# Performance work log

Hardware: AMD Instinct MI355X
Metric: run time of the kernel (lower is better)

Reference implementation:

```python
"""Hybrid streaming-encoder trunk (parallel head groups, DeepNorm post-LN).

Inputs:
  x        (BATCH, SEQ, D_MODEL) float32 residual-stream input (embedded frames)
  ln0_g/b  (D_MODEL,)  entry LayerNorm
  w_in     (DEPTH, D_MODEL, IN_COLS) single combined input projection, columns
           [q | k | v | z_attn | B | C | h | z_conv], each of width GROUP_W
  rel_bias (DEPTH, ATT_HEADS, 2*MAX_REL+1) learned clipped relative-position bias
  conv_w   (DEPTH, CONV_WIDTH, GROUP_W) depthwise causal conv taps
  conv_b   (DEPTH, GROUP_W) conv bias
  w_out    (DEPTH, MIX_W, D_MODEL) single output projection (DeepNorm-scaled init)
  ln_g/b   (DEPTH, D_MODEL) post-LayerNorm per layer
Output: (BATCH, SEQ, D_MODEL)

Per layer: h = W_out[ silu(z_a) * ChunkAttn(q,k,v) ; silu(z_c) * (B * conv3(C * h)) ]
           x <- LayerNorm(alpha * x + h)
"""
import math
import jax, jax.numpy as jnp
from jax import lax
import numpy as np

D_MODEL = 1024
BATCH = 32
SEQ = 2048
DEPTH = 1

CHUNK = 64
LEFT_CHUNKS = 8
BAND = (LEFT_CHUNKS + 1) * CHUNK
MIX_W = D_MODEL
GROUP_W = MIX_W // 2
ATT_HEADS = 8
HEAD_DIM = GROUP_W // ATT_HEADS
CONV_WIDTH = 3
MAX_REL = 128
IN_COLS = 8 * GROUP_W
LN_EPS = 1e-5
ALPHA = (2.0 * DEPTH) ** 0.25
BETA = (8.0 * DEPTH) ** -0.25


def layer_norm(x, g, b):
    xf = x.astype(jnp.float32)
    mu = jnp.mean(xf, axis=-1, keepdims=True)
    var = jnp.mean(jnp.square(xf - mu), axis=-1, keepdims=True)
    y = (xf - mu) * lax.rsqrt(var + LN_EPS)
    return (y * g.astype(jnp.float32) + b.astype(jnp.float32)).astype(x.dtype)


def chunk_attention(q, k, v, rel_bias):
    """q,k,v: (B, S, H, Dh). Each chunk attends to itself and LEFT_CHUNKS previous chunks."""
    bsz, seq, nh, dh = q.shape
    n_chunks = seq // CHUNK
    scale = 1.0 / math.sqrt(dh)
    qi = np.arange(CHUNK)[:, None] + LEFT_CHUNKS * CHUNK
    kj = np.arange(BAND)[None, :]
    rel_idx = np.clip(qi - kj, -MAX_REL, MAX_REL) + MAX_REL
    bias = rel_bias.astype(jnp.float32)[:, rel_idx]
    pad = ((0, 0), (LEFT_CHUNKS * CHUNK, 0), (0, 0), (0, 0))
    kp = jnp.pad(k, pad)
    vp = jnp.pad(v, pad)
    qc = q.reshape(bsz, n_chunks, CHUNK, nh, dh).transpose(1, 0, 2, 3, 4)
    band_off = jnp.arange(BAND) - LEFT_CHUNKS * CHUNK

    def one_chunk(args):
        c, qb = args
        start = c * CHUNK
        kb = lax.dynamic_slice_in_dim(kp, start, BAND, axis=1)
        vb = lax.dynamic_slice_in_dim(vp, start, BAND, axis=1)
        s = jnp.einsum('bqhd,bkhd->bhqk', qb, kb).astype(jnp.float32) * scale + bias[None]
        valid = (start + band_off) >= 0
        s = jnp.where(valid[None, None, None, :], s, jnp.float32(-1e30))
        p = jax.nn.softmax(s, axis=-1).astype(vb.dtype)
        return jnp.einsum('bhqk,bkhd->bqhd', p, vb)

    out = lax.map(one_chunk, (jnp.arange(n_chunks), qc))
    return out.transpose(1, 0, 2, 3, 4).reshape(bsz, seq, nh * dh)


def short_gated_conv(bg, cg, h, conv_w, conv_b):
    """y = B * causal_depthwise_conv3(C * h); all (B, S, GROUP_W)."""
    u = cg * h
    up = jnp.pad(u, ((0, 0), (CONV_WIDTH - 1, 0), (0, 0)))
    seq = u.shape[1]
    conv = conv_b + sum(conv_w[i] * up[:, i:i + seq] for i in range(CONV_WIDTH))
    return bg * conv


def mixer_layer(x, w_in, rel_bias, conv_w, conv_b, w_out):
    bsz, seq, _ = x.shape
    proj = jnp.einsum('bsd,de->bse', x, w_in)
    q, k, v, z_a, bg, cg, h, z_c = jnp.split(proj, 8, axis=-1)
    heads = lambda t: t.reshape(bsz, seq, ATT_HEADS, HEAD_DIM)
    y_att = chunk_attention(heads(q), heads(k), heads(v), rel_bias) * jax.nn.silu(z_a)
    y_conv = short_gated_conv(bg, cg, h, conv_w, conv_b) * jax.nn.silu(z_c)
    y = jnp.concatenate([y_att, y_conv], axis=-1)
    return jnp.einsum('bse,ed->bsd', y, w_out)


def setup_inputs(seed: int = 0) -> dict:
    key = jax.random.key(seed)
    ks = jax.random.split(key, 12)
    f32 = jnp.float32
    x = jax.random.normal(ks[0], (BATCH, SEQ, D_MODEL), f32)
    ln0_g = 1.0 + 0.01 * jax.random.normal(ks[1], (D_MODEL,), f32)
    ln0_b = 0.01 * jax.random.normal(ks[2], (D_MODEL,), f32)
    w_in = jax.random.normal(ks[3], (DEPTH, D_MODEL, IN_COLS), f32) * D_MODEL ** -0.5
    rel_bias = 0.1 * jax.random.normal(ks[4], (DEPTH, ATT_HEADS, 2 * MAX_REL + 1), f32)
    conv_w = jax.random.normal(ks[5], (DEPTH, CONV_WIDTH, GROUP_W), f32) * CONV_WIDTH ** -0.5
    conv_b = 0.01 * jax.random.normal(ks[6], (DEPTH, GROUP_W), f32)
    w_out = jax.random.normal(ks[7], (DEPTH, MIX_W, D_MODEL), f32) * (MIX_W ** -0.5) * BETA
    ln_g = 1.0 + 0.01 * jax.random.normal(ks[8], (DEPTH, D_MODEL), f32)
    ln_b = 0.01 * jax.random.normal(ks[9], (DEPTH, D_MODEL), f32)
    return {"x": x, "ln0_g": ln0_g, "ln0_b": ln0_b, "w_in": w_in, "rel_bias": rel_bias,
            "conv_w": conv_w, "conv_b": conv_b, "w_out": w_out, "ln_g": ln_g, "ln_b": ln_b}


def reference(x, ln0_g, ln0_b, w_in, rel_bias, conv_w, conv_b, w_out, ln_g, ln_b):
    x = layer_norm(x, ln0_g, ln0_b)
    for l in range(DEPTH):
        h = mixer_layer(x, w_in[l], rel_bias[l], conv_w[l], conv_b[l], w_out[l])
        x = layer_norm(ALPHA * x + h, ln_g[l], ln_b[l])
    return x
```

## Files before the change

kernel.hip:

```cpp
#include <hip/hip_runtime.h>
#include <hip/hip_cooperative_groups.h>
#include <cstdio>
#include <cstdint>
namespace cg = cooperative_groups;
namespace pg8 {
#define PG8_LAS __attribute__((address_space(3)))
typedef unsigned short bf16_t;
typedef short bf16x8 __attribute__((ext_vector_type(8)));
typedef float f32x4 __attribute__((ext_vector_type(4)));
typedef unsigned u32x4 __attribute__((ext_vector_type(4)));
constexpr int BM = 256, BK = 64, HALF = 128, HTB = HALF * BK * 2  , STAGE_BYTES = 8 * HTB, NXCD = 8, WGM = 8;

__host__ __device__ __forceinline__ int lds_byte(int r, int c) { const int st = (r >> 4) * 2 + (c >> 5), rr = r & 15, cc = c & 31, ob = rr * 64 + cc * 2; return st * 1024 + (ob ^ (((ob >> 9) & 1) << 5)); }
__host__ __device__ __forceinline__ void stage_rc(int b, int& R, int& C) { const int st = b / 1024, sb = b % 1024, swz = sb ^ (((sb >> 9) & 1) << 5); R = (st >> 1) * 16 + swz / 64; C = (st & 1) * 32 + (swz % 64) / 2; }
__host__ __device__ __forceinline__ int perm32(int rho) { const int n = rho >> 4, i = rho & 15; return 8 * (i >> 2) + 4 * n + (i & 3); }

struct Unit { int pm, pn; };
struct Gemm { const bf16_t* A; const bf16_t* Bt; int M, N, K; };

struct StaticOrder {
    int nM, nN, nwg, G, c;
    __host__ __device__ void init(int M, int N, int G_, int c_) { nM = M / BM; nN = N / BM; nwg = nM * nN; G = G_; c = c_; }
    __host__ __device__ bool next(int i, Unit& u) const {
        const long L = (long)i * G + c; if (L >= nwg) return false;
        int wgid = (int)L; { const int q = nwg / NXCD, r = nwg % NXCD, xcd = wgid % NXCD, off = wgid / NXCD; wgid = (xcd < r ? xcd * (q + 1) : r * (q + 1) + (xcd - r) * q) + off; }
        const int nig = WGM * nN, gid = wgid / nig, fm = gid * WGM, gsz = (nM - fm) < WGM ? (nM - fm) : WGM;
        u.pm = fm + ((wgid % nig) % gsz); u.pn = (wgid % nig) / gsz; return true;
    }
    __device__ __forceinline__ void a_ready(const Unit&) const {}
    __device__ __forceinline__ void done(const Unit&) const {}
};

__device__ __forceinline__ unsigned cvt_pk_bf16(float lo, float hi) { unsigned r; asm volatile("v_cvt_pk_bf16_f32 %0, %1, %2" : "=v"(r) : "v"(lo), "v"(hi)); return r; }
typedef float f32x2 __attribute__((ext_vector_type(2)));
__device__ __forceinline__ f32x2 gelu_pk(f32x2 v) {
    const f32x2 av = __builtin_elementwise_abs(v), d = av * 0.2316418882f + 1.0f;
    f32x2 t; t.x = __builtin_amdgcn_rcpf(d.x); t.y = __builtin_amdgcn_rcpf(d.y);
    f32x2 q = t * 0.5307027145f + (-0.7265760135f); q = q * t + 0.7107068705f; q = q * t + (-0.142248368f); q = q * t + 0.127414796f; q = q * t;
    const f32x2 s = (v * v) * (-0.72134752044f);
    f32x2 e; e.x = __builtin_amdgcn_exp2f(s.x); e.y = __builtin_amdgcn_exp2f(s.y);
    const f32x2 m = v * (q * e), r = v - m;
    f32x2 o; o.x = v.x < 0.f ? m.x : r.x; o.y = v.y < 0.f ? m.y : r.y; return o;
}

template <int ACT  > struct EpiBf16 {
    static constexpr bool PERM = true, AFTER_DRAIN = false; static_assert(ACT == 0 || ACT == 1, "EpiBf16: ACT is 0 (none) or 1 (gelu_pk)");
    bf16_t* O; int ldc; const float* bias; int split_cols; size_t split_stride; float scale0;
    __device__ __forceinline__ void operator()(const f32x4 (&acc)[2][2][4][2], const Unit& u, int wr, int wc, int fr, int fq) const {
        const int row0 = u.pm * BM + wr * 64 + fr; int colt = u.pn * BM; bf16_t* base = O;
        float sc = 1.f; if (split_cols) { const int t = colt / split_cols; base += (size_t)t * split_stride; colt -= t * split_cols; if (t == 0) sc = scale0; }
        const int col0 = colt + wc * 32 + 8 * fq, bcol0 = u.pn * BM + wc * 32 + 8 * fq;
        f32x4 bv[2][2];
#pragma unroll
        for (int bj = 0; bj < 2; ++bj)
#pragma unroll
            for (int n = 0; n < 2; ++n) bv[bj][n] = bias ? *(const f32x4*)(bias + bcol0 + bj * HALF + 4 * n) : (f32x4){0.f, 0.f, 0.f, 0.f};
#pragma unroll
        for (int ai = 0; ai < 2; ++ai)
#pragma unroll
            for (int m = 0; m < 4; ++m) { bf16_t* rowp = base + (size_t)(row0 + ai * HALF + m * 16) * ldc + col0;
#pragma unroll
                for (int bj = 0; bj < 2; ++bj) { f32x4 v0 = acc[ai][bj][m][0] + bv[bj][0], v1 = acc[ai][bj][m][1] + bv[bj][1];
                    if (ACT == 1) { f32x2 a = gelu_pk((f32x2){v0[0], v0[1]}), b = gelu_pk((f32x2){v0[2], v0[3]}), c = gelu_pk((f32x2){v1[0], v1[1]}), d = gelu_pk((f32x2){v1[2], v1[3]});
                        v0 = (f32x4){a.x, a.y, b.x, b.y}; v1 = (f32x4){c.x, c.y, d.x, d.y}; }
                    v0 = v0 * sc; v1 = v1 * sc; u32x4 w; w.x = cvt_pk_bf16(v0[0], v0[1]); w.y = cvt_pk_bf16(v0[2], v0[3]); w.z = cvt_pk_bf16(v1[0], v1[1]); w.w = cvt_pk_bf16(v1[2], v1[3]);
                    *(u32x4*)(rowp + bj * HALF) = w; } }
    }
};
__device__ __forceinline__ float bf_lo(unsigned u) { return __uint_as_float(u << 16); }
__device__ __forceinline__ float bf_hi(unsigned u) { return __uint_as_float(u & 0xffff0000u); }
struct EpiRes {
    static constexpr bool PERM = true, AFTER_DRAIN = false;
    float* out; const bf16_t* xn; int ldc; float alpha;
    __device__ __forceinline__ void operator()(const f32x4 (&acc)[2][2][4][2], const Unit& u, int wr, int wc, int fr, int fq) const {
        const int row0 = u.pm * BM + wr * 64 + fr, col0 = u.pn * BM + wc * 32 + 8 * fq;
#pragma unroll
        for (int ai = 0; ai < 2; ++ai)
#pragma unroll
            for (int m = 0; m < 4; ++m) { const size_t off = (size_t)(row0 + ai * HALF + m * 16) * ldc + col0;
#pragma unroll
                for (int bj = 0; bj < 2; ++bj) { const u32x4 xv = *(const u32x4*)(xn + off + bj * HALF);
                    const f32x4 a0 = (f32x4){bf_lo(xv.x), bf_hi(xv.x), bf_lo(xv.y), bf_hi(xv.y)}, a1 = (f32x4){bf_lo(xv.z), bf_hi(xv.z), bf_lo(xv.w), bf_hi(xv.w)};
                    *(f32x4*)(out + off + bj * HALF) = acc[ai][bj][m][0] + a0 * alpha;
                    *(f32x4*)(out + off + bj * HALF + 4) = acc[ai][bj][m][1] + a1 * alpha; } }
    }
};
struct PanelOrder {
    int nM, G, c;
    __device__ bool next(int i, Unit& u) const { const int panel = c + (i >> 2) * G; if (panel >= nM) return false; u.pm = panel; u.pn = i & 3; return true; }
    __device__ __forceinline__ void a_ready(const Unit&) const {}
    __device__ __forceinline__ void done(const Unit&) const {}
};
template <class Epi, class Sched, bool ALIGN_EPI = false, bool SP2 = false>
__device__ __forceinline__ void gemm_phase(PG8_LAS unsigned char* lds, const Gemm g, const Sched& S, const Epi& E) {
    const int tid = threadIdx.x, wid = __builtin_amdgcn_readfirstlane(tid >> 6), lane = tid & 63, wr = wid >> 2, wc = wid & 3, fr = lane & 15, fq = lane >> 4;
    const int K = g.K, nt = K / BK;
    unsigned voffA[2], voffB[2];
#pragma unroll
    for (int i = 0; i < 2; ++i) { int R, C; stage_rc(tid * 16 + i * 8192, R, C); const int Rb = Epi::PERM ? ((R & ~31) + perm32(R & 31)) : R;
        voffA[i] = (unsigned)(R * K + C) * 2u; voffB[i] = (unsigned)(Rb * K + C) * 2u; }
    const size_t kstep = (size_t)(BK * 2);
    const size_t hstep = (size_t)HALF * K * 2;
    const size_t tstep = 2 * hstep;
    const unsigned ldsw = (unsigned)wid * 1024u;
    const int aoff = lds_byte(wr * 64 + fr, fq * 8), boff = lds_byte(wc * 32 + fr, fq * 8);
#define PG8_SA(b, h) (((b) * 2 + (h)) * HTB)
#define PG8_SB(b, h) ((4 + (b) * 2 + (h)) * HTB)
#define PG8_STAGE(bufoff, gbase, voff) do { _Pragma("unroll") for (int _i = 0; _i < 2; ++_i) \
        __builtin_amdgcn_global_load_lds((const unsigned*)((const char*)(gbase) + (voff)[_i]), (PG8_LAS unsigned*)(lds + (bufoff) + ldsw + _i * 8192), 16, 0, 0); } while (0)
#define PG8_LDA(dst, b, h) do { _Pragma("unroll") for (int m = 0; m < 4; ++m) _Pragma("unroll") for (int k = 0; k < 2; ++k) dst[m][k] = *(const PG8_LAS bf16x8*)(lds + PG8_SA(b, h) + aoff + m * 2048 + k * 1024); } while (0)
#define PG8_LDB(dst, b, h) do { _Pragma("unroll") for (int n = 0; n < 2; ++n) _Pragma("unroll") for (int k = 0; k < 2; ++k) dst[n][k] = *(const PG8_LAS bf16x8*)(lds + PG8_SB(b, h) + boff + n * 2048 + k * 1024); } while (0)
#define PG8_MMA(ai, bj, At, Bt) do { __builtin_amdgcn_s_setprio(1); _Pragma("unroll") for (int m = 0; m < 4; ++m) _Pragma("unroll") for (int n = 0; n < 2; ++n) _Pragma("unroll") for (int k = 0; k < 2; ++k) \
        acc[ai][bj][m][n] = __builtin_amdgcn_mfma_f32_16x16x32_bf16(Bt[n][k], At[m][k], acc[ai][bj][m][n], 0, 0, 0); __builtin_amdgcn_s_setprio(0); } while (0)
#define PG8_WAIT_V(n) asm volatile("s_waitcnt vmcnt(" #n ")" ::: "memory")
#define PG8_WAIT_L(n) asm volatile("s_waitcnt lgkmcnt(" #n ")" ::: "memory")
#define PG8_BAR __builtin_amdgcn_s_barrier()
#define PG8_SCHED __builtin_amdgcn_sched_barrier(0)
    Unit cur, nxt; int ui = 0;
    if (!S.next(0, cur)) return;
    f32x4 acc[2][2][4][2];
#pragma unroll
    for (int a = 0; a < 2; ++a)
#pragma unroll
        for (int b = 0; b < 2; ++b)
#pragma unroll
            for (int m = 0; m < 4; ++m)
#pragma unroll
                for (int n = 0; n < 2; ++n) acc[a][b][m][n] = (f32x4){0.f, 0.f, 0.f, 0.f};
    bf16x8 At[4][2], B0[2][2], B1[2][2];
    const char* cA = (const char*)g.A + (size_t)cur.pm * tstep; const char* cB = (const char*)g.Bt + (size_t)cur.pn * tstep;
    S.a_ready(cur);
    if constexpr (SP2) {
        PG8_STAGE(PG8_SB(0, 0), cB, voffB); PG8_STAGE(PG8_SB(0, 1), cB + hstep, voffB); PG8_STAGE(PG8_SA(0, 0), cA, voffA); PG8_STAGE(PG8_SA(0, 1), cA + hstep, voffA);
        if (wr == 1) PG8_BAR;
        PG8_WAIT_V(2); PG8_BAR;
        PG8_STAGE(PG8_SB(1, 0), cB + kstep, voffB); PG8_STAGE(PG8_SA(1, 0), cA + kstep, voffA); PG8_STAGE(PG8_SB(1, 1), cB + hstep + kstep, voffB);
        PG8_WAIT_V(6); PG8_BAR;
    } else {
        PG8_STAGE(PG8_SB(0, 0), cB, voffB); PG8_STAGE(PG8_SA(0, 0), cA, voffA); PG8_STAGE(PG8_SB(0, 1), cB + hstep, voffB); PG8_STAGE(PG8_SA(0, 1), cA + hstep, voffA);
        if (wr == 1) PG8_BAR;
        PG8_WAIT_V(4); PG8_BAR;
        PG8_STAGE(PG8_SB(1, 0), cB + kstep, voffB); PG8_STAGE(PG8_SA(1, 0), cA + kstep, voffA); PG8_STAGE(PG8_SB(1, 1), cB + hstep + kstep, voffB);
        PG8_WAIT_V(6); PG8_BAR;
    }
    for (;;) {
        const bool has_next = S.next(ui + 1, nxt);
        const char* nA = has_next ? (const char*)g.A + (size_t)nxt.pm * tstep : cA; const char* nB = has_next ? (const char*)g.Bt + (size_t)nxt.pn * tstep : cB;
        for (int t = 0; t < nt; t += 2) {
            const bool last = (t == nt - 2);
            const char* a1 = cA + (size_t)(t + 1) * kstep;
            const char* a2 = last ? nA : cA + (size_t)(t + 2) * kstep; const char* b2 = last ? nB : cB + (size_t)(t + 2) * kstep;
            const char* a3 = a2 + kstep; const char* b3 = b2 + kstep;
            if (last && has_next) S.a_ready(nxt);
            if constexpr (SP2) {
            PG8_LDB(B0, 0, 0); PG8_LDB(B1, 0, 1); PG8_SCHED; PG8_LDA(At, 0, 0); PG8_STAGE(PG8_SA(1, 1), a1 + hstep, voffA);
            PG8_WAIT_V(8); PG8_WAIT_L(0); PG8_BAR; PG8_MMA(0, 0, At, B0); PG8_MMA(0, 1, At, B1); PG8_BAR; PG8_SCHED;
            PG8_LDA(At, 0, 1); PG8_STAGE(PG8_SB(0, 0), b2, voffB); PG8_STAGE(PG8_SB(0, 1), b2 + hstep, voffB); PG8_STAGE(PG8_SA(0, 0), a2, voffA);
            PG8_WAIT_V(8); PG8_WAIT_L(0); PG8_BAR; PG8_MMA(1, 0, At, B0); PG8_MMA(1, 1, At, B1); PG8_BAR; PG8_SCHED;
            PG8_LDB(B0, 1, 0); PG8_LDB(B1, 1, 1); PG8_SCHED; PG8_LDA(At, 1, 0); PG8_STAGE(PG8_SA(0, 1), a2 + hstep, voffA);
            PG8_WAIT_V(8); PG8_WAIT_L(0); PG8_BAR; PG8_MMA(0, 0, At, B0); PG8_MMA(0, 1, At, B1); PG8_BAR; PG8_SCHED;
            PG8_LDA(At, 1, 1); PG8_STAGE(PG8_SB(1, 0), b3, voffB); PG8_STAGE(PG8_SB(1, 1), b3 + hstep, voffB); PG8_STAGE(PG8_SA(1, 0), a3, voffA);
            PG8_WAIT_V(8); PG8_WAIT_L(0); PG8_BAR; PG8_MMA(1, 0, At, B0); PG8_MMA(1, 1, At, B1); PG8_BAR; PG8_SCHED;
            } else {
            PG8_LDB(B0, 0, 0); PG8_SCHED; PG8_LDA(At, 0, 0); PG8_STAGE(PG8_SA(1, 1), a1 + hstep, voffA);
            PG8_WAIT_L(8); PG8_BAR; PG8_WAIT_L(0); PG8_MMA(0, 0, At, B0); PG8_BAR; PG8_SCHED;
            PG8_LDB(B1, 0, 1); PG8_STAGE(PG8_SB(0, 0), b2, voffB);
            PG8_BAR; PG8_WAIT_L(0); PG8_MMA(0, 1, At, B1); PG8_BAR;
            PG8_LDA(At, 0, 1); PG8_STAGE(PG8_SA(0, 0), a2, voffA);
            PG8_BAR; PG8_WAIT_L(0); PG8_MMA(1, 0, At, B0); PG8_BAR; PG8_SCHED;
            PG8_STAGE(PG8_SB(0, 1), b2 + hstep, voffB);
            PG8_WAIT_V(6); PG8_BAR; PG8_MMA(1, 1, At, B1); PG8_BAR;
            PG8_LDB(B0, 1, 0); PG8_SCHED; PG8_LDA(At, 1, 0); PG8_STAGE(PG8_SA(0, 1), a2 + hstep, voffA);
            PG8_WAIT_L(8); PG8_BAR; PG8_WAIT_L(0); PG8_MMA(0, 0, At, B0); PG8_BAR; PG8_SCHED;
            PG8_LDB(B1, 1, 1); PG8_STAGE(PG8_SB(1, 0), b3, voffB);
            PG8_BAR; PG8_WAIT_L(0); PG8_MMA(0, 1, At, B1); PG8_BAR;
            PG8_LDA(At, 1, 1); PG8_STAGE(PG8_SA(1, 0), a3, voffA);
            PG8_BAR; PG8_WAIT_L(0); PG8_MMA(1, 0, At, B0); PG8_BAR; PG8_SCHED;
            PG8_STAGE(PG8_SB(1, 1), b3 + hstep, voffB);
            PG8_WAIT_V(6); PG8_BAR; PG8_MMA(1, 1, At, B1); PG8_BAR;
            }
        }
        if constexpr (ALIGN_EPI) { if (wr == 0) PG8_BAR; }
        if constexpr (!Epi::AFTER_DRAIN) { E(acc, cur, wr, wc, fr, fq); S.done(cur); }
        if (!has_next) break;
#pragma unroll
        for (int a = 0; a < 2; ++a)
#pragma unroll
            for (int b = 0; b < 2; ++b)
#pragma unroll
                for (int m = 0; m < 4; ++m)
#pragma unroll
                    for (int n = 0; n < 2; ++n) acc[a][b][m][n] = (f32x4){0.f, 0.f, 0.f, 0.f};
        cur = nxt; cA = nA; cB = nB; ++ui;
        if constexpr (ALIGN_EPI) { if (wr == 1) PG8_BAR; }
    }
    PG8_WAIT_V(0);
    if constexpr (!ALIGN_EPI) { if (wr == 0) PG8_BAR; }
    PG8_BAR;
    if constexpr (Epi::AFTER_DRAIN) { E.fused(acc, cur, wr, wc, fr, fq, lds, wid, lane); S.done(cur); }
#undef PG8_SA
#undef PG8_SB
#undef PG8_STAGE
#undef PG8_LDA
#undef PG8_LDB
#undef PG8_MMA
#undef PG8_WAIT_V
#undef PG8_WAIT_L
#undef PG8_BAR
#undef PG8_SCHED
}
}

constexpr int NB = 32, SEQ = 2048, DM = 1024, MROWS = NB * SEQ;
constexpr int GW = 512, NHEAD = 8, HD = 64, CHUNK = 64, LEFTC = 8;
constexpr int LDP = 3584;
constexpr int COL_Q = 0, COL_K = 512, COL_ZA = 1024, COL_B = 1536, COL_C = 2048, COL_H = 2560, COL_ZC = 3072;
constexpr int LDV = MROWS;
constexpr float LN_EPS = 1e-5f;
constexpr float ALPHA = 1.189207115002721f;
constexpr float LOG2E = 1.4426950408889634f;
constexpr int TABN = 320;

constexpr size_t MiB = 1u << 20;
constexpr size_t WS_W1T = 0, WS_WVT = 8 * MiB, WS_W2T = 10 * MiB, WS_XN = 16 * MiB, WS_PROJ = 144 * MiB, WS_VT = 592 * MiB, WS_Y = 656 * MiB, WS_END = 784 * MiB;

constexpr int NWAVES = 8;
constexpr int RING_BYTES = 131072, MISC_OFF = RING_BYTES, LDS_BYTES = 147456;

#define LAS __attribute__((address_space(3)))
typedef unsigned short bf16;
typedef unsigned v4u __attribute__((ext_vector_type(4)));
typedef unsigned v2u __attribute__((ext_vector_type(2)));
typedef float f32x4 __attribute__((ext_vector_type(4)));
typedef float f32x16 __attribute__((ext_vector_type(16)));
typedef short bf16x8 __attribute__((ext_vector_type(8)));
typedef float f32x2_t __attribute__((ext_vector_type(2)));
typedef __bf16 bf16x2_t __attribute__((ext_vector_type(2)));

__device__ __forceinline__ unsigned cvtpk(float lo, float hi) { f32x2_t v = {lo, hi}; bf16x2_t b = __builtin_convertvector(v, bf16x2_t); return __builtin_bit_cast(unsigned, b); }
__device__ __forceinline__ float bflo(unsigned u) { return __uint_as_float(u << 16); }
__device__ __forceinline__ float bfhi(unsigned u) { return __uint_as_float(u & 0xffff0000u); }
__device__ __forceinline__ float silu_f(float z) { return z * __builtin_amdgcn_rcpf(1.0f + __builtin_amdgcn_exp2f(-z * LOG2E)); }
__device__ __forceinline__ float wave_sum(float v) {
#pragma unroll
    for (int o = 1; o < 64; o <<= 1) v += __shfl_xor(v, o);
    return v;
}

__device__ __forceinline__ void p0_transpose_item(const float* W, int K, int N, bf16* dst  , LAS float* scr, int k0, int n0, int lane) {
#pragma unroll 8
    for (int i = 0; i < 32; ++i) { const int kk = 2 * i + (lane >> 5); scr[kk * 33 + (lane & 31)] = W[(size_t)(k0 + kk) * N + n0 + (lane & 31)]; }
    asm volatile("s_waitcnt lgkmcnt(0)" ::: "memory");
    const int c = lane & 7;
#pragma unroll
    for (int j = 0; j < 4; ++j) { const int n = (lane >> 3) + 8 * j; const LAS float* s = scr + (8 * c) * 33 + n;
        v4u o; o.x = cvtpk(s[0 * 33], s[1 * 33]); o.y = cvtpk(s[2 * 33], s[3 * 33]); o.z = cvtpk(s[4 * 33], s[5 * 33]); o.w = cvtpk(s[6 * 33], s[7 * 33]);
        *(v4u*)(dst + (size_t)n * K + k0 + 8 * c) = o; }
    asm volatile("s_waitcnt lgkmcnt(0)" ::: "memory");
}
__device__ __forceinline__ void ln_row_to_bf16(const float* xrow, const float* g, const float* bt, bf16* orow, int lane) {
    const f32x4* xr = (const f32x4*)xrow + lane;
    f32x4 v[4]; float s = 0.f;
#pragma unroll
    for (int j = 0; j < 4; ++j) { v[j] = xr[64 * j]; s += (v[j].x + v[j].y) + (v[j].z + v[j].w); }
    const float mean = wave_sum(s) * (1.f / DM); float s2 = 0.f;
#pragma unroll
    for (int j = 0; j < 4; ++j) { v[j] = v[j] - mean; s2 += (v[j].x * v[j].x + v[j].y * v[j].y) + (v[j].z * v[j].z + v[j].w * v[j].w); }
    const float rstd = 1.f / sqrtf(wave_sum(s2) * (1.f / DM) + LN_EPS);
    v2u* o8 = (v2u*)orow + lane;
#pragma unroll
    for (int j = 0; j < 4; ++j) { const f32x4 gg = ((const f32x4*)g)[lane + 64 * j], bb = ((const f32x4*)bt)[lane + 64 * j]; const f32x4 y = v[j] * rstd * gg + bb;
        v2u w; w.x = cvtpk(y.x, y.y); w.y = cvtpk(y.z, y.w); o8[64 * j] = w; }
}
__device__ __forceinline__ void ln_row_inplace(float* row, const float* g, const float* bt, int lane) {
    f32x4* xr = (f32x4*)row + lane;
    f32x4 v[4]; float s = 0.f;
#pragma unroll
    for (int j = 0; j < 4; ++j) { v[j] = xr[64 * j]; s += (v[j].x + v[j].y) + (v[j].z + v[j].w); }
    const float mean = wave_sum(s) * (1.f / DM); float s2 = 0.f;
#pragma unroll
    for (int j = 0; j < 4; ++j) { v[j] = v[j] - mean; s2 += (v[j].x * v[j].x + v[j].y * v[j].y) + (v[j].z * v[j].z + v[j].w * v[j].w); }
    const float rstd = 1.f / sqrtf(wave_sum(s2) * (1.f / DM) + LN_EPS);
#pragma unroll
    for (int j = 0; j < 4; ++j) { const f32x4 gg = ((const f32x4*)g)[lane + 64 * j], bb = ((const f32x4*)bt)[lane + 64 * j]; xr[64 * j] = v[j] * rstd * gg + bb; }
}

#define MFMA32(a, b, c) __builtin_amdgcn_mfma_f32_32x32x16_bf16((a), (b), (c), 0, 0, 0)
#ifndef NQB
#define NQB 1
#endif
__device__ __forceinline__ void attn_unit(int b, int h, int c, int qoff, const bf16* __restrict__ PJ, const bf16* __restrict__ VT, bf16* __restrict__ Y, const LAS float* tab, int lane) {
    const int q32 = lane & 31, hi = lane >> 5;
    const int pk = (q32 & 0x13) | ((q32 & 4) << 1) | ((q32 & 8) >> 1);
    const size_t row0 = (size_t)b * SEQ + (size_t)c * CHUNK + qoff;
    bf16x8 qf[NQB][4];
#pragma unroll
    for (int qb = 0; qb < NQB; ++qb)
#pragma unroll
        for (int d0 = 0; d0 < 4; ++d0) qf[qb][d0] = *(const bf16x8*)(PJ + (row0 + qb * 32 + q32) * LDP + COL_Q + h * HD + d0 * 16 + hi * 8);
    f32x16 o[NQB][2];
#pragma unroll
    for (int i = 0; i < NQB; ++i)
#pragma unroll
        for (int j = 0; j < 2; ++j)
#pragma unroll
            for (int r = 0; r < 16; ++r) o[i][j][r] = 0.f;
    float mref[NQB], lsum[NQB];
#pragma unroll
    for (int i = 0; i < NQB; ++i) { mref[i] = 0.f; lsum[i] = 0.f; }
    const int t0 = c >= LEFTC ? c - LEFTC : 0;
    const int nblk = 2 * (c - t0 + 1);
    const bf16* kp = PJ + ((size_t)b * SEQ + (size_t)t0 * CHUNK + pk) * LDP + COL_K + h * HD + hi * 8;
    const bf16* vp = VT + (size_t)(h * HD + q32) * LDV + (size_t)b * SEQ + (size_t)t0 * CHUNK + hi * 8;
    const float SC = 0.125f * LOG2E;
    const float cbias = tab[TABN - 1];
    bf16x8 kA[4], vA[2][2], kB[4];
#define LOADK(KF, blk) do { \
    _Pragma("unroll") for (int d0 = 0; d0 < 4; ++d0) KF[d0] = *(const bf16x8*)(kp + (size_t)(blk) * 32 * LDP + d0 * 16); } while (0)
#define LOADV(VF, blk) do { \
    _Pragma("unroll") for (int db = 0; db < 2; ++db) _Pragma("unroll") for (int s_ = 0; s_ < 2; ++s_) VF[db][s_] = *(const bf16x8*)(vp + (size_t)db * 32 * LDV + (blk) * 32 + s_ * 16); } while (0)
#define BLOCK(KF, VF, blk, KB, FIRST) do { \
    const int delta_ = c - (t0 + ((blk) >> 1)); \
    f32x16 s_[NQB]; \
    _Pragma("unroll") for (int qb = 0; qb < NQB; ++qb) { \
        _Pragma("unroll") for (int r = 0; r < 16; ++r) s_[qb][r] = 0.f; \
        _Pragma("unroll") for (int d0 = 0; d0 < 4; ++d0) s_[qb] = MFMA32(KF[d0], qf[qb][d0], s_[qb]); } \
    if (delta_ >= 3) { \
        _Pragma("unroll") for (int qb = 0; qb < NQB; ++qb) _Pragma("unroll") for (int r = 0; r < 16; ++r) s_[qb][r] = s_[qb][r] * SC + cbias; \
    } else { \
        _Pragma("unroll") for (int qb = 0; qb < NQB; ++qb) { const LAS float* tb_ = tab + (128 + 64 * delta_ + qoff + qb * 32 + q32 - (KB) * 32 - 8 * hi); \
            _Pragma("unroll") for (int r = 0; r < 16; ++r) s_[qb][r] = s_[qb][r] * SC + tb_[-(16 * (r >> 3) + (r & 7))]; } \
    } \
    bf16x8 pf_[NQB][2]; \
    _Pragma("unroll") for (int qb = 0; qb < NQB; ++qb) { \
        float rm_ = fmaxf(s_[qb][0], s_[qb][1]); \
        _Pragma("unroll") for (int r = 2; r < 16; ++r) rm_ = fmaxf(rm_, s_[qb][r]); \
        rm_ = fmaxf(rm_, __shfl_xor(rm_, 32)); \
        if (FIRST) { mref[qb] = rm_; } \
        else { const float dl_ = rm_ - mref[qb]; \
            if (__any(dl_ > 8.f)) { const float d_ = dl_ > 8.f ? dl_ : 0.f; mref[qb] += d_; const float f_ = __builtin_amdgcn_exp2f(-d_); lsum[qb] *= f_; \
                _Pragma("unroll") for (int r = 0; r < 16; ++r) { o[qb][0][r] *= f_; o[qb][1][r] *= f_; } } } \
        float ps_ = 0.f; \
        _Pragma("unroll") for (int r = 0; r < 16; ++r) { s_[qb][r] = __builtin_amdgcn_exp2f(s_[qb][r] - mref[qb]); ps_ += s_[qb][r]; } \
        lsum[qb] += ps_; \
        _Pragma("unroll") for (int sl = 0; sl < 2; ++sl) { v4u w_; w_.x = cvtpk(s_[qb][8 * sl + 0], s_[qb][8 * sl + 1]); w_.y = cvtpk(s_[qb][8 * sl + 2], s_[qb][8 * sl + 3]); \
            w_.z = cvtpk(s_[qb][8 * sl + 4], s_[qb][8 * sl + 5]); w_.w = cvtpk(s_[qb][8 * sl + 6], s_[qb][8 * sl + 7]); pf_[qb][sl] = __builtin_bit_cast(bf16x8, w_); } } \
    _Pragma("unroll") for (int qb = 0; qb < NQB; ++qb) _Pragma("unroll") for (int db = 0; db < 2; ++db) _Pragma("unroll") for (int sl = 0; sl < 2; ++sl) \
        o[qb][db] = MFMA32(VF[db][sl], pf_[qb][sl], o[qb][db]); } while (0)

    LOADK(kA, 0);
    for (int j = 0; j < nblk; j += 2) {
        LOADV(vA, j); LOADK(kB, j + 1);
        if (j == 0) { BLOCK(kA, vA, j, 0, true); } else { BLOCK(kA, vA, j, 0, false); }
        LOADV(vA, j + 1); if (j + 2 < nblk) LOADK(kA, j + 2);
        BLOCK(kB, vA, j + 1, 1, false);
    }
#undef LOADK
#undef LOADV
#undef BLOCK
#pragma unroll
    for (int qb = 0; qb < NQB; ++qb) {
        const float lt = lsum[qb] + __shfl_xor(lsum[qb], 32);
        const float inv = 1.0f / lt;
        const size_t row = row0 + qb * 32 + q32;
#pragma unroll
        for (int db = 0; db < 2; ++db)
#pragma unroll
            for (int g = 0; g < 4; ++g) {
                const int d = db * 32 + 8 * g + 4 * hi;
                const v2u z = *(const v2u*)(PJ + row * LDP + COL_ZA + h * HD + d);
                const float y0 = o[qb][db][4 * g + 0] * inv * silu_f(bflo(z.x)), y1 = o[qb][db][4 * g + 1] * inv * silu_f(bfhi(z.x));
                const float y2 = o[qb][db][4 * g + 2] * inv * silu_f(bflo(z.y)), y3 = o[qb][db][4 * g + 3] * inv * silu_f(bfhi(z.y));
                v2u w; w.x = cvtpk(y0, y1); w.y = cvtpk(y2, y3);
                *(v2u*)(Y + row * DM + h * HD + d) = w;
            }
    }
}

__device__ __forceinline__ void unpack8(const v4u v, float (&f)[8]) { f[0] = bflo(v.x); f[1] = bfhi(v.x); f[2] = bflo(v.y); f[3] = bfhi(v.y); f[4] = bflo(v.z); f[5] = bfhi(v.z); f[6] = bflo(v.w); f[7] = bfhi(v.w); }
__device__ __forceinline__ void conv_strip(size_t tok0, int ntok, bool seq_start, const bf16* __restrict__ PJ, bf16* __restrict__ Y, const float* __restrict__ cw, const float* __restrict__ cbv, int lane) {
    const int ch0 = lane * 8;
    float w0[8], w1[8], w2[8], bb[8], u1[8], u2[8];
#pragma unroll
    for (int e = 0; e < 8; ++e) { w0[e] = cw[ch0 + e]; w1[e] = cw[GW + ch0 + e]; w2[e] = cw[2 * GW + ch0 + e]; bb[e] = cbv[ch0 + e]; u1[e] = 0.f; u2[e] = 0.f; }
    if (!seq_start) {
        float c1[8], h1[8], c2[8], h2[8];
        unpack8(*(const v4u*)(PJ + (tok0 - 1) * LDP + COL_C + ch0), c1); unpack8(*(const v4u*)(PJ + (tok0 - 1) * LDP + COL_H + ch0), h1);
        unpack8(*(const v4u*)(PJ + (tok0 - 2) * LDP + COL_C + ch0), c2); unpack8(*(const v4u*)(PJ + (tok0 - 2) * LDP + COL_H + ch0), h2);
#pragma unroll
        for (int e = 0; e < 8; ++e) { u1[e] = c1[e] * h1[e]; u2[e] = c2[e] * h2[e]; }
    }
#pragma unroll 4
    for (int t = 0; t < ntok; ++t) {
        const bf16* pr = PJ + (tok0 + t) * LDP + ch0;
        float bv[8], cv[8], hv[8], zv[8], y[8];
        unpack8(*(const v4u*)(pr + COL_B), bv); unpack8(*(const v4u*)(pr + COL_C), cv); unpack8(*(const v4u*)(pr + COL_H), hv); unpack8(*(const v4u*)(pr + COL_ZC), zv);
#pragma unroll
        for (int e = 0; e < 8; ++e) { const float u0 = cv[e] * hv[e]; const float cvv = bb[e] + w0[e] * u2[e] + w1[e] * u1[e] + w2[e] * u0; y[e] = bv[e] * cvv * silu_f(zv[e]); u2[e] = u1[e]; u1[e] = u0; }
        v4u w; w.x = cvtpk(y[0], y[1]); w.y = cvtpk(y[2], y[3]); w.z = cvtpk(y[4], y[5]); w.w = cvtpk(y[6], y[7]);
        *(v4u*)(Y + (tok0 + t) * DM + GW + ch0) = w;
    }
}

#ifndef SKIP_ATTN
#define ATTN_CALL { const int uu = (int)u; if (NQB == 2) attn_unit(b, h, 31 - uu, 0, PJ, VT, Y, tab + h * TABN, lane); else attn_unit(b, h, 31 - (uu >> 1), (uu & 1) * 32, PJ, VT, Y, tab + h * TABN, lane); }
#else
#define ATTN_CALL
#endif
#ifndef SKIP_CONV
#define CONV_CALL const size_t tok0 = (size_t)bh * 256 + (size_t)(u - NATT) * 32; conv_strip(tok0, 32, (tok0 % SEQ) == 0, PJ, Y, a.convw, a.convb, lane);
#else
#define CONV_CALL
#endif
struct Args { const float* x; const float* ln0g; const float* ln0b; const float* win; const float* relb; const float* convw; const float* convb; const float* wout; const float* lng; const float* lnb;
              float* out; unsigned char* ws; int ph_lo, ph_hi; };
#ifndef MK_NLAUNCH
#define MK_NLAUNCH 1
#endif
constexpr int NPHASE = 4;
constexpr unsigned NATT = (NQB == 2) ? 32u : 64u;

#ifndef LB2
#define LB2 2
#endif
__global__ void __launch_bounds__(NWAVES * 64, LB2) fwd_megakernel(Args a) {
    extern __shared__ __attribute__((aligned(16))) unsigned char lds_raw[];
    LAS unsigned char* lds = (LAS unsigned char*)lds_raw;
    volatile LAS unsigned* MISC = (volatile LAS unsigned*)(lds + MISC_OFF);
    cg::grid_group grid = cg::this_grid();
    const int tid = threadIdx.x, lane = tid & 63, wave = __builtin_amdgcn_readfirstlane(tid >> 6);
    const int G = gridDim.x, bx = blockIdx.x;
    unsigned char* ws = a.ws;
    bf16* W1T = (bf16*)(ws + WS_W1T); bf16* WVT = (bf16*)(ws + WS_WVT); bf16* W2T = (bf16*)(ws + WS_W2T);
    bf16* XN = (bf16*)(ws + WS_XN); bf16* PJ = (bf16*)(ws + WS_PROJ); bf16* VT = (bf16*)(ws + WS_VT); bf16* Y = (bf16*)(ws + WS_Y);
    if (tid < 64) MISC[tid] = 0u;
    __syncthreads();
    const int lo = a.ph_lo, hi = a.ph_hi;
#ifdef ONLY_P2
#define IN(k) ((k) == 2 && lo <= 2)
#else
#define IN(k) (lo <= (k) && (k) < hi)
#endif
#define SEAM(k) do { if (IN(k) && IN((k) + 1)) grid.sync(); } while (0)

    if (IN(0)) {
        LAS float* scr = (LAS float*)(lds + wave * 16384);
        const int gw = bx * NWAVES + wave, NGW = G * NWAVES;
        constexpr int I_IN = (DM / 64) * (4096 / 32), I_OUT = (DM / 64) * (DM / 32);
        for (int it = gw; it < I_IN + I_OUT; it += NGW) {
            if (it < I_IN) { const int kb = it / 128, nb = it % 128, n0 = nb * 32, grp = n0 / GW, within = n0 % GW;
                bf16* dst = (grp == 2) ? (WVT + (size_t)within * DM) : (W1T + (size_t)((grp < 2 ? grp : grp - 1) * GW + within) * DM);
                p0_transpose_item(a.win, DM, 4096, dst, scr, kb * 64, n0, lane); }
            else { const int r = it - I_IN, kb = r / 32, nb = r % 32; p0_transpose_item(a.wout, DM, DM, W2T + (size_t)(nb * 32) * DM, scr, kb * 64, nb * 32, lane); }
        }
        for (int m = gw; m < MROWS; m += NGW) ln_row_to_bf16(a.x + (size_t)m * DM, a.ln0g, a.ln0b, XN + (size_t)m * DM, lane);
    }
    SEAM(0);

    if (IN(1)) {
        { pg8::Gemm g{XN, W1T, MROWS, LDP, DM}; pg8::StaticOrder S; S.init(MROWS, LDP, G, bx);
          pg8::EpiBf16<0> E{PJ, LDP, nullptr, 0, 0, 1.f};
          pg8::gemm_phase<pg8::EpiBf16<0>, pg8::StaticOrder, true, true>(lds, g, S, E); }
        { pg8::Gemm g{WVT, XN, GW, MROWS, DM}; pg8::StaticOrder S; S.init(GW, MROWS, G, bx);
          pg8::EpiBf16<0> E{VT, LDV, nullptr, 0, 0, 1.f};
          pg8::gemm_phase<pg8::EpiBf16<0>, pg8::StaticOrder, true, true>(lds, g, S, E); }
    }
    SEAM(1);

    if (IN(2)) {
        LAS float* tab = (LAS float*)lds;
        for (int i = tid; i < NHEAD * TABN; i += NWAVES * 64) { const int hh = i / TABN, j = i % TABN; tab[i] = a.relb[hh * 257 + (j < 256 ? j : 256)] * LOG2E; }
        __syncthreads();
        int iter = 0;
        for (int bh = bx; bh < NB * NHEAD; bh += G, ++iter) {
            const int b = bh >> 3, h = bh & 7;
            for (;;) {
                unsigned u = 0;
                if (lane == 0) u = __hip_atomic_fetch_add((LAS unsigned*)&MISC[16 + (iter & 15)], 1u, __ATOMIC_RELAXED, __HIP_MEMORY_SCOPE_WORKGROUP);
                u = __builtin_amdgcn_readfirstlane(u);
                if (u >= NATT + 8u) break;
                if (u < NATT) { ATTN_CALL }
                else { CONV_CALL }
            }
        }
        __syncthreads();
    }
    SEAM(2);

    if (IN(3)) {
        pg8::Gemm g{Y, W2T, MROWS, DM, DM}; pg8::PanelOrder S{MROWS / 256, G, bx};
        pg8::EpiRes E{a.out, XN, DM, ALPHA};
        pg8::gemm_phase<pg8::EpiRes, pg8::PanelOrder, true, true>(lds, g, S, E);
        asm volatile("s_waitcnt vmcnt(0)" ::: "memory");
        __syncthreads();
        __builtin_amdgcn_fence(__ATOMIC_ACQUIRE, "agent");
        for (int panel = bx; panel < MROWS / 256; panel += G)
            for (int r = wave; r < 256; r += NWAVES) ln_row_inplace(a.out + ((size_t)panel * 256 + r) * DM, a.lng, a.lnb, lane);
    }
#undef IN
#undef SEAM
}

extern "C" void kernel_launch(void* const* d_in, const int* in_sizes, int n_in, void* d_out, int out_size, void* d_ws, size_t ws_size, hipStream_t stream) {
    static int grid = 0;
    if (grid == 0) {
        if (n_in != 10 || in_sizes[0] != MROWS * DM || out_size != MROWS * DM || ws_size < WS_END) { fprintf(stderr, "kernel_launch: unexpected shapes / workspace (n_in %d, ws %zu)\n", n_in, ws_size); grid = -1; return; }
        int dev = 0, cus = 0, per_cu = 0;
        if (hipGetDevice(&dev) != hipSuccess || hipDeviceGetAttribute(&cus, hipDeviceAttributeMultiprocessorCount, dev) != hipSuccess) { grid = -1; return; }
        if (hipFuncSetAttribute((const void*)fwd_megakernel, hipFuncAttributeMaxDynamicSharedMemorySize, LDS_BYTES) != hipSuccess) { fprintf(stderr, "kernel_launch: hipFuncSetAttribute failed\n"); grid = -1; return; }
        if (hipOccupancyMaxActiveBlocksPerMultiprocessor(&per_cu, (const void*)fwd_megakernel, NWAVES * 64, LDS_BYTES) != hipSuccess || per_cu < 1) { fprintf(stderr, "kernel_launch: occupancy query says %d\n", per_cu); per_cu = 1; }
        (void)hipGetLastError();
        grid = cus;
    }
    if (grid < 0) return;
    Args a{};
    a.x = (const float*)d_in[0]; a.ln0g = (const float*)d_in[1]; a.ln0b = (const float*)d_in[2]; a.win = (const float*)d_in[3]; a.relb = (const float*)d_in[4];
    a.convw = (const float*)d_in[5]; a.convb = (const float*)d_in[6]; a.wout = (const float*)d_in[7]; a.lng = (const float*)d_in[8]; a.lnb = (const float*)d_in[9];
    a.out = (float*)d_out; a.ws = (unsigned char*)d_ws;
    for (int li = 0; li < MK_NLAUNCH; ++li) {
        a.ph_lo = (MK_NLAUNCH == 1) ? 0 : li; a.ph_hi = (MK_NLAUNCH == 1) ? NPHASE : li + 1;
        void* args[] = {&a};
        const hipError_t e = hipLaunchCooperativeKernel((const void*)fwd_megakernel, dim3(grid), dim3(NWAVES * 64), args, LDS_BYTES, stream);
        if (e != hipSuccess) { fprintf(stderr, "kernel_launch: cooperative launch failed: %s (grid %d)\n", hipGetErrorString(e), grid); break; }
    }
}
```

Measured before the change: 1.376 ms.

## Stage attention K/V tiles in LDS via async DMA ring shared across chunk groups

Attention is restructured so each workgroup handles groups of four query chunks with eight waves. K and V tiles are brought into a six-slot LDS ring with global_load_lds DMA and shared by all waves, replacing per-wave direct global loads and the atomic work queue. The softmax scale is folded into the Q projection epilogue. The relative-bias table is shifted by its far-clip value, so the constant bias is dropped and only the three nearest tiles add bias terms. This trades barriers and LDS capacity for fewer redundant global loads, and adds REP_* repeat loops used for profiling.

```diff
diff --git a/kernel.hip b/kernel.hip
--- a/kernel.hip
+++ b/kernel.hip
@@ -286,95 +286,90 @@
 }
 
 #define MFMA32(a, b, c) __builtin_amdgcn_mfma_f32_32x32x16_bf16((a), (b), (c), 0, 0, 0)
-#ifndef NQB
-#define NQB 1
-#endif
-__device__ __forceinline__ void attn_unit(int b, int h, int c, int qoff, const bf16* __restrict__ PJ, const bf16* __restrict__ VT, bf16* __restrict__ Y, const LAS float* tab, int lane) {
-    const int q32 = lane & 31, hi = lane >> 5;
+constexpr int ATT_NSLOT = 6, ATT_SLOTB = 8192, ATT_LDS_V = ATT_NSLOT * ATT_SLOTB, ATT_LDS_TAB = 2 * ATT_NSLOT * ATT_SLOTB;
+__device__ __forceinline__ void glds16(const void* gsrc, unsigned lds_dst) { unsigned keep;
+    asm volatile("s_mov_b32 %0, m0\n\ts_mov_b32 m0, %2\n\ts_nop 0\n\tglobal_load_lds_dwordx4 %1, off\n\ts_mov_b32 m0, %0" : "=&s"(keep) : "v"(gsrc), "s"(lds_dst) : "memory"); }
+#define ATT_WAIT_BAR(N) asm volatile("s_waitcnt vmcnt(" #N ") lgkmcnt(0)\n\ts_barrier" ::: "memory")
+#define ATT_BAR() asm volatile("s_waitcnt lgkmcnt(0)\n\ts_barrier" ::: "memory")
+__device__ __forceinline__ void attn_group(int b, int h, int g, const bf16* __restrict__ PJ, const bf16* __restrict__ VT, bf16* __restrict__ Y, LAS unsigned char* lds, int wid, int lane) {
+    const int q32 = lane & 31, hi = lane >> 5, cw = wid >> 1, half = wid & 1;
     const int pk = (q32 & 0x13) | ((q32 & 4) << 1) | ((q32 & 8) >> 1);
-    const size_t row0 = (size_t)b * SEQ + (size_t)c * CHUNK + qoff;
-    bf16x8 qf[NQB][4];
-#pragma unroll
-    for (int qb = 0; qb < NQB; ++qb)
-#pragma unroll
-        for (int d0 = 0; d0 < 4; ++d0) qf[qb][d0] = *(const bf16x8*)(PJ + (row0 + qb * 32 + q32) * LDP + COL_Q + h * HD + d0 * 16 + hi * 8);
-    f32x16 o[NQB][2];
-#pragma unroll
-    for (int i = 0; i < NQB; ++i)
-#pragma unroll
-        for (int j = 0; j < 2; ++j)
-#pragma unroll
-            for (int r = 0; r < 16; ++r) o[i][j][r] = 0.f;
-    float mref[NQB], lsum[NQB];
-#pragma unroll
-    for (int i = 0; i < NQB; ++i) { mref[i] = 0.f; lsum[i] = 0.f; }
-    const int t0 = c >= LEFTC ? c - LEFTC : 0;
-    const int nblk = 2 * (c - t0 + 1);
-    const bf16* kp = PJ + ((size_t)b * SEQ + (size_t)t0 * CHUNK + pk) * LDP + COL_K + h * HD + hi * 8;
-    const bf16* vp = VT + (size_t)(h * HD + q32) * LDV + (size_t)b * SEQ + (size_t)t0 * CHUNK + hi * 8;
-    const float SC = 0.125f * LOG2E;
-    const float cbias = tab[TABN - 1];
-    bf16x8 kA[4], vA[2][2], kB[4];
-#define LOADK(KF, blk) do { \
-    _Pragma("unroll") for (int d0 = 0; d0 < 4; ++d0) KF[d0] = *(const bf16x8*)(kp + (size_t)(blk) * 32 * LDP + d0 * 16); } while (0)
-#define LOADV(VF, blk) do { \
-    _Pragma("unroll") for (int db = 0; db < 2; ++db) _Pragma("unroll") for (int s_ = 0; s_ < 2; ++s_) VF[db][s_] = *(const bf16x8*)(vp + (size_t)db * 32 * LDV + (blk) * 32 + s_ * 16); } while (0)
-#define BLOCK(KF, VF, blk, KB, FIRST) do { \
-    const int delta_ = c - (t0 + ((blk) >> 1)); \
-    f32x16 s_[NQB]; \
-    _Pragma("unroll") for (int qb = 0; qb < NQB; ++qb) { \
-        _Pragma("unroll") for (int r = 0; r < 16; ++r) s_[qb][r] = 0.f; \
-        _Pragma("unroll") for (int d0 = 0; d0 < 4; ++d0) s_[qb] = MFMA32(KF[d0], qf[qb][d0], s_[qb]); } \
-    if (delta_ >= 3) { \
-        _Pragma("unroll") for (int qb = 0; qb < NQB; ++qb) _Pragma("unroll") for (int r = 0; r < 16; ++r) s_[qb][r] = s_[qb][r] * SC + cbias; \
-    } else { \
-        _Pragma("unroll") for (int qb = 0; qb < NQB; ++qb) { const LAS float* tb_ = tab + (128 + 64 * delta_ + qoff + qb * 32 + q32 - (KB) * 32 - 8 * hi); \
-            _Pragma("unroll") for (int r = 0; r < 16; ++r) s_[qb][r] = s_[qb][r] * SC + tb_[-(16 * (r >> 3) + (r & 7))]; } \
-    } \
-    bf16x8 pf_[NQB][2]; \
-    _Pragma("unroll") for (int qb = 0; qb < NQB; ++qb) { \
-        float rm_ = fmaxf(s_[qb][0], s_[qb][1]); \
-        _Pragma("unroll") for (int r = 2; r < 16; ++r) rm_ = fmaxf(rm_, s_[qb][r]); \
+    const int c0 = 4 * g, base = c0 - 8, tmax = c0 + 3;
+    const size_t brow = (size_t)b * SEQ;
+    const size_t qrow = brow + (size_t)(c0 + cw) * CHUNK + half * 32 + q32;
+    const LAS float* tab = (const LAS float*)(lds + ATT_LDS_TAB);
+    bf16x8 qf[4];
+#pragma unroll
+    for (int d0 = 0; d0 < 4; ++d0) qf[d0] = *(const bf16x8*)(PJ + qrow * LDP + COL_Q + h * HD + d0 * 16 + hi * 8);
+    const bf16* ksrc = PJ + (brow + lane) * LDP + COL_K + h * HD + wid * 8;
+    const bf16* vsrc = VT + (size_t)(h * HD + lane) * LDV + brow + wid * 8;
+    const unsigned lds0 = (unsigned)(uintptr_t)lds;
+    const unsigned kdst = lds0 + wid * 1024, vdst = lds0 + ATT_LDS_V + wid * 1024;
+#define DMA_TILE(i) do { int T_ = base + (i); T_ = T_ < 0 ? 0 : (T_ > tmax ? tmax : T_); \
+        glds16(ksrc + (size_t)T_ * CHUNK * LDP, (unsigned)__builtin_amdgcn_readfirstlane(kdst + ((i) % ATT_NSLOT) * ATT_SLOTB)); \
+        glds16(vsrc + (size_t)T_ * CHUNK, (unsigned)__builtin_amdgcn_readfirstlane(vdst + ((i) % ATT_NSLOT) * ATT_SLOTB)); } while (0)
+    DMA_TILE(0); DMA_TILE(1); DMA_TILE(2); DMA_TILE(3); DMA_TILE(4); DMA_TILE(5);
+    f32x16 o[2], negm;
+#pragma unroll
+    for (int r = 0; r < 16; ++r) { o[0][r] = 0.f; o[1][r] = 0.f; negm[r] = 0.f; }
+    float mref = 0.f, lsum = 0.f; bool started = false;
+    ATT_WAIT_BAR(4);
+#define ATT_STEP(s) do { \
+    const int T_s = base + (s) + cw; \
+    if (T_s >= 0) { \
+        const unsigned so_ = (unsigned)(((s) + cw) % ATT_NSLOT) * ATT_SLOTB; \
+        const LAS unsigned char* kb_ = lds + so_ + hi * 1024 + pk * 16; \
+        f32x16 sA = negm, sB = negm; \
+        _Pragma("unroll") for (int d0 = 0; d0 < 4; ++d0) { const bf16x8 k0_ = *(const LAS bf16x8*)(kb_ + d0 * 2048), k1_ = *(const LAS bf16x8*)(kb_ + d0 * 2048 + 512); \
+            sA = MFMA32(k0_, qf[d0], sA); sB = MFMA32(k1_, qf[d0], sB); } \
+        if ((s) >= 6) { const LAS float* tb_ = tab + (128 + 64 * (8 - (s)) + half * 32 + q32 - 8 * hi); \
+            _Pragma("unroll") for (int r = 0; r < 16; ++r) { sA[r] += tb_[-(16 * (r >> 3) + (r & 7))]; sB[r] += tb_[-32 - (16 * (r >> 3) + (r & 7))]; } } \
+        float rm_ = fmaxf(sA[0], sB[0]); \
+        _Pragma("unroll") for (int r = 1; r < 16; ++r) rm_ = fmaxf(rm_, fmaxf(sA[r], sB[r])); \
         rm_ = fmaxf(rm_, __shfl_xor(rm_, 32)); \
-        if (FIRST) { mref[qb] = rm_; } \
-        else { const float dl_ = rm_ - mref[qb]; \
-            if (__any(dl_ > 8.f)) { const float d_ = dl_ > 8.f ? dl_ : 0.f; mref[qb] += d_; const float f_ = __builtin_amdgcn_exp2f(-d_); lsum[qb] *= f_; \
-                _Pragma("unroll") for (int r = 0; r < 16; ++r) { o[qb][0][r] *= f_; o[qb][1][r] *= f_; } } } \
+        const bool need_ = started ? (rm_ > 8.f) : true; \
+        if (__any(need_)) { const float d_ = need_ ? rm_ : 0.f; mref += d_; const float f_ = __builtin_amdgcn_exp2f(-d_); lsum *= f_; \
+            _Pragma("unroll") for (int r = 0; r < 16; ++r) { o[0][r] *= f_; o[1][r] *= f_; sA[r] -= d_; sB[r] -= d_; negm[r] = -mref; } } \
+        started = true; \
         float ps_ = 0.f; \
-        _Pragma("unroll") for (int r = 0; r < 16; ++r) { s_[qb][r] = __builtin_amdgcn_exp2f(s_[qb][r] - mref[qb]); ps_ += s_[qb][r]; } \
-        lsum[qb] += ps_; \
-        _Pragma("unroll") for (int sl = 0; sl < 2; ++sl) { v4u w_; w_.x = cvtpk(s_[qb][8 * sl + 0], s_[qb][8 * sl + 1]); w_.y = cvtpk(s_[qb][8 * sl + 2], s_[qb][8 * sl + 3]); \
-            w_.z = cvtpk(s_[qb][8 * sl + 4], s_[qb][8 * sl + 5]); w_.w = cvtpk(s_[qb][8 * sl + 6], s_[qb][8 * sl + 7]); pf_[qb][sl] = __builtin_bit_cast(bf16x8, w_); } } \
-    _Pragma("unroll") for (int qb = 0; qb < NQB; ++qb) _Pragma("unroll") for (int db = 0; db < 2; ++db) _Pragma("unroll") for (int sl = 0; sl < 2; ++sl) \
-        o[qb][db] = MFMA32(VF[db][sl], pf_[qb][sl], o[qb][db]); } while (0)
-
-    LOADK(kA, 0);
-    for (int j = 0; j < nblk; j += 2) {
-        LOADV(vA, j); LOADK(kB, j + 1);
-        if (j == 0) { BLOCK(kA, vA, j, 0, true); } else { BLOCK(kA, vA, j, 0, false); }
-        LOADV(vA, j + 1); if (j + 2 < nblk) LOADK(kA, j + 2);
-        BLOCK(kB, vA, j + 1, 1, false);
-    }
-#undef LOADK
-#undef LOADV
-#undef BLOCK
-#pragma unroll
-    for (int qb = 0; qb < NQB; ++qb) {
-        const float lt = lsum[qb] + __shfl_xor(lsum[qb], 32);
+        _Pragma("unroll") for (int r = 0; r < 16; ++r) { sA[r] = __builtin_amdgcn_exp2f(sA[r]); sB[r] = __builtin_amdgcn_exp2f(sB[r]); ps_ += sA[r] + sB[r]; } \
+        lsum += ps_; \
+        bf16x8 pf_[4]; \
+        { v4u w_; w_.x = cvtpk(sA[0], sA[1]); w_.y = cvtpk(sA[2], sA[3]); w_.z = cvtpk(sA[4], sA[5]); w_.w = cvtpk(sA[6], sA[7]); pf_[0] = __builtin_bit_cast(bf16x8, w_); \
+          w_.x = cvtpk(sA[8], sA[9]); w_.y = cvtpk(sA[10], sA[11]); w_.z = cvtpk(sA[12], sA[13]); w_.w = cvtpk(sA[14], sA[15]); pf_[1] = __builtin_bit_cast(bf16x8, w_); \
+          w_.x = cvtpk(sB[0], sB[1]); w_.y = cvtpk(sB[2], sB[3]); w_.z = cvtpk(sB[4], sB[5]); w_.w = cvtpk(sB[6], sB[7]); pf_[2] = __builtin_bit_cast(bf16x8, w_); \
+          w_.x = cvtpk(sB[8], sB[9]); w_.y = cvtpk(sB[10], sB[11]); w_.z = cvtpk(sB[12], sB[13]); w_.w = cvtpk(sB[14], sB[15]); pf_[3] = __builtin_bit_cast(bf16x8, w_); } \
+        const LAS unsigned char* vb_ = lds + ATT_LDS_V + so_ + hi * 1024 + q32 * 16; \
+        _Pragma("unroll") for (int sl = 0; sl < 4; ++sl) { const bf16x8 v0_ = *(const LAS bf16x8*)(vb_ + sl * 2048), v1_ = *(const LAS bf16x8*)(vb_ + sl * 2048 + 512); \
+            o[0] = MFMA32(v0_, pf_[sl], o[0]); o[1] = MFMA32(v1_, pf_[sl], o[1]); } \
+    } } while (0)
+    ATT_STEP(0); ATT_WAIT_BAR(2); DMA_TILE(6);
+    ATT_STEP(1); ATT_WAIT_BAR(2); DMA_TILE(7);
+    ATT_STEP(2); ATT_WAIT_BAR(2); DMA_TILE(8);
+    ATT_STEP(3); ATT_WAIT_BAR(2); DMA_TILE(9);
+    ATT_STEP(4); ATT_WAIT_BAR(2); DMA_TILE(10);
+    ATT_STEP(5); ATT_WAIT_BAR(2); DMA_TILE(11);
+    ATT_STEP(6); ATT_WAIT_BAR(2);
+    ATT_STEP(7); ATT_WAIT_BAR(0);
+    ATT_STEP(8); ATT_BAR();
+#undef ATT_STEP
+#undef DMA_TILE
+    {
+        const float lt = lsum + __shfl_xor(lsum, 32);
         const float inv = 1.0f / lt;
-        const size_t row = row0 + qb * 32 + q32;
 #pragma unroll
         for (int db = 0; db < 2; ++db)
 #pragma unroll
-            for (int g = 0; g < 4; ++g) {
-                const int d = db * 32 + 8 * g + 4 * hi;
-                const v2u z = *(const v2u*)(PJ + row * LDP + COL_ZA + h * HD + d);
-                const float y0 = o[qb][db][4 * g + 0] * inv * silu_f(bflo(z.x)), y1 = o[qb][db][4 * g + 1] * inv * silu_f(bfhi(z.x));
-                const float y2 = o[qb][db][4 * g + 2] * inv * silu_f(bflo(z.y)), y3 = o[qb][db][4 * g + 3] * inv * silu_f(bfhi(z.y));
+            for (int gg = 0; gg < 4; ++gg) {
+                const int d = db * 32 + 8 * gg + 4 * hi;
+                const v2u z = *(const v2u*)(PJ + qrow * LDP + COL_ZA + h * HD + d);
+                const float y0 = o[db][4 * gg + 0] * inv * silu_f(bflo(z.x)), y1 = o[db][4 * gg + 1] * inv * silu_f(bfhi(z.x));
+                const float y2 = o[db][4 * gg + 2] * inv * silu_f(bflo(z.y)), y3 = o[db][4 * gg + 3] * inv * silu_f(bfhi(z.y));
                 v2u w; w.x = cvtpk(y0, y1); w.y = cvtpk(y2, y3);
-                *(v2u*)(Y + row * DM + h * HD + d) = w;
+                *(v2u*)(Y + qrow * DM + h * HD + d) = w;
             }
     }
+    asm volatile("s_waitcnt vmcnt(0)" ::: "memory");
 }
 
 __device__ __forceinline__ void unpack8(const v4u v, float (&f)[8]) { f[0] = bflo(v.x); f[1] = bfhi(v.x); f[2] = bflo(v.y); f[3] = bfhi(v.y); f[4] = bflo(v.z); f[5] = bfhi(v.z); f[6] = bflo(v.w); f[7] = bfhi(v.w); }
@@ -402,23 +397,24 @@
     }
 }
 
-#ifndef SKIP_ATTN
-#define ATTN_CALL { const int uu = (int)u; if (NQB == 2) attn_unit(b, h, 31 - uu, 0, PJ, VT, Y, tab + h * TABN, lane); else attn_unit(b, h, 31 - (uu >> 1), (uu & 1) * 32, PJ, VT, Y, tab + h * TABN, lane); }
-#else
-#define ATTN_CALL
-#endif
-#ifndef SKIP_CONV
-#define CONV_CALL const size_t tok0 = (size_t)bh * 256 + (size_t)(u - NATT) * 32; conv_strip(tok0, 32, (tok0 % SEQ) == 0, PJ, Y, a.convw, a.convb, lane);
-#else
-#define CONV_CALL
-#endif
 struct Args { const float* x; const float* ln0g; const float* ln0b; const float* win; const float* relb; const float* convw; const float* convb; const float* wout; const float* lng; const float* lnb;
               float* out; unsigned char* ws; int ph_lo, ph_hi; };
 #ifndef MK_NLAUNCH
 #define MK_NLAUNCH 1
 #endif
 constexpr int NPHASE = 4;
-constexpr unsigned NATT = (NQB == 2) ? 32u : 64u;
+#ifndef REP_P0
+#define REP_P0 1
+#endif
+#ifndef REP_P3
+#define REP_P3 1
+#endif
+#ifndef REP_P1
+#define REP_P1 1
+#endif
+#ifndef REP_P2
+#define REP_P2 1
+#endif
 
 #ifndef LB2
 #define LB2 2
@@ -443,6 +439,7 @@
 #endif
 #define SEAM(k) do { if (IN(k) && IN((k) + 1)) grid.sync(); } while (0)
 
+    for (int rep0 = 0; rep0 < REP_P0; ++rep0)
     if (IN(0)) {
         LAS float* scr = (LAS float*)(lds + wave * 16384);
         const int gw = bx * NWAVES + wave, NGW = G * NWAVES;
@@ -457,9 +454,10 @@
     }
     SEAM(0);
 
+    for (int rep1 = 0; rep1 < REP_P1; ++rep1)
     if (IN(1)) {
         { pg8::Gemm g{XN, W1T, MROWS, LDP, DM}; pg8::StaticOrder S; S.init(MROWS, LDP, G, bx);
-          pg8::EpiBf16<0> E{PJ, LDP, nullptr, 0, 0, 1.f};
+          pg8::EpiBf16<0> E{PJ, LDP, nullptr, GW, (size_t)GW, 0.125f * LOG2E};
           pg8::gemm_phase<pg8::EpiBf16<0>, pg8::StaticOrder, true, true>(lds, g, S, E); }
         { pg8::Gemm g{WVT, XN, GW, MROWS, DM}; pg8::StaticOrder S; S.init(GW, MROWS, G, bx);
           pg8::EpiBf16<0> E{VT, LDV, nullptr, 0, 0, 1.f};
@@ -467,26 +465,23 @@
     }
     SEAM(1);
 
+    for (int rep2 = 0; rep2 < REP_P2; ++rep2)
     if (IN(2)) {
-        LAS float* tab = (LAS float*)lds;
-        for (int i = tid; i < NHEAD * TABN; i += NWAVES * 64) { const int hh = i / TABN, j = i % TABN; tab[i] = a.relb[hh * 257 + (j < 256 ? j : 256)] * LOG2E; }
-        __syncthreads();
-        int iter = 0;
-        for (int bh = bx; bh < NB * NHEAD; bh += G, ++iter) {
+        if (rep2 > 0) { if (tid < 64) MISC[tid] = 0u; __syncthreads(); }
+        for (int bh = bx; bh < NB * NHEAD; bh += G) {
             const int b = bh >> 3, h = bh & 7;
-            for (;;) {
-                unsigned u = 0;
-                if (lane == 0) u = __hip_atomic_fetch_add((LAS unsigned*)&MISC[16 + (iter & 15)], 1u, __ATOMIC_RELAXED, __HIP_MEMORY_SCOPE_WORKGROUP);
-                u = __builtin_amdgcn_readfirstlane(u);
-                if (u >= NATT + 8u) break;
-                if (u < NATT) { ATTN_CALL }
-                else { CONV_CALL }
-            }
+            LAS float* tab = (LAS float*)(lds + ATT_LDS_TAB);
+            __syncthreads();
+            for (int i = tid; i < TABN; i += NWAVES * 64) tab[i] = (a.relb[h * 257 + (i < 256 ? i : 256)] - a.relb[h * 257 + 256]) * LOG2E;
+            __syncthreads();
+            for (int g = 0; g < 8; ++g) attn_group(b, h, g, PJ, VT, Y, lds, wave, lane);
+            { const size_t tok0 = (size_t)bh * 256 + (size_t)wave * 32; conv_strip(tok0, 32, (tok0 % SEQ) == 0, PJ, Y, a.convw, a.convb, lane); }
         }
         __syncthreads();
     }
     SEAM(2);
 
+    for (int rep3 = 0; rep3 < REP_P3; ++rep3)
     if (IN(3)) {
         pg8::Gemm g{Y, W2T, MROWS, DM, DM}; pg8::PanelOrder S{MROWS / 256, G, bx};
         pg8::EpiRes E{a.out, XN, DM, ALPHA};
```

Measured after the change: 1.269 ms. -7.7%, faster.
